# Kernel optimization log

Hardware: AMD Instinct MI355X
Metric: run time of the kernel (lower is better)

The kernel has to match this reference:

```python
import math, functools
import jax, jax.numpy as jnp
from jax import lax

D_MODEL = 1024
BATCH = 8
SEQ = 2048
DEPTH = 1
DEC_BATCH = 32
DEC_SEQ = 8
PAST_LEN = 8192
PAGE_SIZE = 128

N_HEADS = 8
N_KV_HEADS = 2
HEAD_DIM = 64
GROUP = N_HEADS // N_KV_HEADS
ATTN_WIDTH = N_HEADS * HEAD_DIM
KV_WIDTH = N_KV_HEADS * HEAD_DIM
ATTN_SCALE = HEAD_DIM ** -0.5
N_IDX_HEADS = 4
IDX_DIM = 64
IDX_SCALE = (IDX_DIM * N_IDX_HEADS) ** -0.5
TOPK_MAX = 256
Q_BLOCK = 128
N_BUCKETS = 32
MAX_DISTANCE = 128
D_CONV = 512
CONV_WIDTH = 3
N_KEYS = 128
N_EXPERTS = N_KEYS * N_KEYS
PEER_HEADS = 8
PEER_KEY_DIM = 128
PEER_HALF = PEER_KEY_DIM // 2
PEER_TOPK_HALF = 16
PEER_TOPK = 16
PEER_BLOCK = 128
DN_ALPHA = (2 * DEPTH) ** 0.25
DN_BETA = (8 * DEPTH) ** -0.25
LN_EPS = 1e-5
MIX_WIDTHS = (ATTN_WIDTH, KV_WIDTH, KV_WIDTH, N_IDX_HEADS * IDX_DIM, N_IDX_HEADS, IDX_DIM,
              D_CONV, D_CONV, D_CONV, D_MODEL, D_MODEL)
D_MIX_IN = sum(MIX_WIDTHS)


def layer_norm(x, g, b):
    xf = x.astype(jnp.float32)
    mu = jnp.mean(xf, axis=-1, keepdims=True)
    var = jnp.mean(jnp.square(xf - mu), axis=-1, keepdims=True)
    return ((xf - mu) * lax.rsqrt(var + LN_EPS)).astype(x.dtype) * g + b


def split_columns(proj):
    parts, start = [], 0
    for w in MIX_WIDTHS:
        parts.append(proj[..., start:start + w])
        start += w
    return parts


def t5_bucket(dist):
    n = jnp.maximum(dist, 0)
    max_exact = N_BUCKETS // 2
    nf = jnp.maximum(n, 1).astype(jnp.float32)
    large = max_exact + (jnp.log(nf / max_exact) / math.log(MAX_DISTANCE / max_exact)
                         * (N_BUCKETS - max_exact)).astype(jnp.int32)
    large = jnp.minimum(large, N_BUCKETS - 1)
    return jnp.where(n < max_exact, n, large)


def indexer_scores(qi, wi, ki, q_pos, k_pos):
    dots = jnp.einsum('bqhd,bld->bqhl', qi, ki).astype(jnp.float32)
    s = jnp.einsum('bqhl,bqh->bql', jax.nn.relu(dots), wi.astype(jnp.float32)) * IDX_SCALE
    mask = k_pos[None, :] <= q_pos[:, None]
    return jnp.where(mask[None], s, -jnp.inf)


def sparse_attend(q, kg, vg, q_pos, sel, rel_bias):
    logits = jnp.einsum('bqgrd,bqkgd->bqgrk', q, kg).astype(jnp.float32) * ATTN_SCALE
    dist = q_pos[None, :, None] - sel
    bias = rel_bias[t5_bucket(dist)]
    bias = bias.reshape(*sel.shape, N_KV_HEADS, GROUP).transpose(0, 1, 3, 4, 2)
    logits = jnp.where((dist >= 0)[:, :, None, None, :], logits + bias.astype(jnp.float32), -jnp.inf)
    p = jax.nn.softmax(logits, axis=-1).astype(vg.dtype)
    o = jnp.einsum('bqgrk,bqkgd->bqgrd', p, vg)
    return o.reshape(o.shape[0], o.shape[1], ATTN_WIDTH)


def attn_prompt(q, k, v, qi, wi, ki, rel_bias):
    B, S = q.shape[0], q.shape[1]
    n_sel = min(TOPK_MAX, S // 4)
    nblk = S // Q_BLOCK
    k_pos = jnp.arange(S)

    def block(args):
        qb, qib, wib, q_pos = args
        scores = indexer_scores(qib, wib, ki, q_pos, k_pos)
        _, sel = lax.top_k(scores, n_sel)
        kg = jax.vmap(lambda kk, ii: kk[ii])(k, sel)
        vg = jax.vmap(lambda vv, ii: vv[ii])(v, sel)
        return sparse_attend(qb, kg, vg, q_pos, sel, rel_bias)

    def to_blocks(a):
        return jnp.swapaxes(a.reshape(B, nblk, Q_BLOCK, *a.shape[2:]), 0, 1)

    pos = jnp.arange(S).reshape(nblk, Q_BLOCK)
    out = lax.map(block, (to_blocks(q), to_blocks(qi), to_blocks(wi), pos))
    return jnp.swapaxes(out, 0, 1).reshape(B, S, ATTN_WIDTH)


def gather_paged(pool, page_table, new_rows, sel):
    B, T, K = sel.shape
    past = page_table.shape[1] * PAGE_SIZE
    is_past = sel < past
    p = jnp.minimum(sel, past - 1)
    phys = jnp.take_along_axis(page_table, (p // PAGE_SIZE).reshape(B, T * K), axis=1).reshape(B, T, K)
    from_past = pool[phys, p % PAGE_SIZE]
    j = jnp.clip(sel - past, 0, new_rows.shape[1] - 1)
    from_new = jax.vmap(lambda n, i: n[i])(new_rows, j)
    return jnp.where(is_past[..., None, None], from_past, from_new)


def attn_sample(q, k_new, v_new, qi, wi, ki_new, cache_k, cache_v, cache_ki, page_table, rel_bias):
    B, T = q.shape[0], q.shape[1]
    past = page_table.shape[1] * PAGE_SIZE
    L = past + T
    n_sel = min(TOPK_MAX, L // 4)
    ki_past = cache_ki[page_table].reshape(B, past, IDX_DIM)
    ki_all = jnp.concatenate([ki_past, ki_new], axis=1)
    q_pos = past + jnp.arange(T)
    scores = indexer_scores(qi, wi, ki_all, q_pos, jnp.arange(L))
    _, sel = lax.top_k(scores, n_sel)
    kg = gather_paged(cache_k, page_table, k_new, sel)
    vg = gather_paged(cache_v, page_table, v_new, sel)
    return sparse_attend(q, kg, vg, q_pos, sel, rel_bias)


def short_conv(bg, cg, xin, prev, conv_w, conv_b):
    u = cg * xin
    up = jnp.concatenate([prev, u], axis=1)
    T = u.shape[1]
    y = conv_b + sum(up[:, j:j + T] * conv_w[j] for j in range(CONV_WIDTH))
    return bg * y, up[:, up.shape[1] - (CONV_WIDTH - 1):]


def peer_ffn(h, wq, k1, k2, u_tab, v_tab):
    lead = h.shape[:-1]
    hf = h.reshape(-1, D_MODEL)
    n = hf.shape[0]
    hf = jnp.pad(hf, ((0, (-n) % PEER_BLOCK), (0, 0)))

    def block(hb):
        q = (hb @ wq).reshape(-1, PEER_HEADS, 2, PEER_HALF)
        s1 = jnp.einsum('nhd,kd->nhk', q[:, :, 0], k1).astype(jnp.float32)
        s2 = jnp.einsum('nhd,kd->nhk', q[:, :, 1], k2).astype(jnp.float32)
        v1, i1 = lax.top_k(s1, PEER_TOPK_HALF)
        v2, i2 = lax.top_k(s2, PEER_TOPK_HALF)
        cand = (v1[..., :, None] + v2[..., None, :]).reshape(*v1.shape[:-1], -1)
        cidx = (i1[..., :, None] * N_KEYS + i2[..., None, :]).reshape(*i1.shape[:-1], -1)
        sv, si = lax.top_k(cand, PEER_TOPK)
        eidx = jnp.take_along_axis(cidx, si, axis=-1)
        g = jax.nn.softmax(sv, axis=-1)
        a = jnp.einsum('nd,nhkd->nhk', hb, u_tab[eidx])
        act = (jax.nn.gelu(a.astype(jnp.float32)) * g).astype(hb.dtype)
        return jnp.einsum('nhk,nhkd->nd', act, v_tab[eidx])

    out = lax.map(block, hf.reshape(-1, PEER_BLOCK, D_MODEL))
    return out.reshape(-1, D_MODEL)[:n].reshape(*lead, D_MODEL)


def decoder_layer(x, c, prev_conv, attn_fn, w_ada, b_ada, w_in, conv_w, conv_b, w_o_attn, w_o_conv,
                  w_out, ln1_g, ln1_b, ln2_g, ln2_b, peer_wq, peer_k1, peer_k2, peer_u, peer_v):
    B, T = x.shape[0], x.shape[1]
    mod = (c @ w_ada + b_ada)[:, None, :]
    sh1, sc1, g1, sh2, sc2, g2 = jnp.split(mod, 6, axis=-1)
    h = x * (1 + sc1) + sh1
    q, k, v, qi, wi, ki, bg, cg, xin, ga, gb = split_columns(h @ w_in)
    q = q.reshape(B, T, N_KV_HEADS, GROUP, HEAD_DIM)
    k = k.reshape(B, T, N_KV_HEADS, HEAD_DIM)
    v = v.reshape(B, T, N_KV_HEADS, HEAD_DIM)
    qi = qi.reshape(B, T, N_IDX_HEADS, IDX_DIM)
    o_attn = attn_fn(q, k, v, qi, wi, ki)
    o_conv, conv_state = short_conv(bg, cg, xin, prev_conv, conv_w, conv_b)
    merged = jax.nn.sigmoid(ga) * (o_attn @ w_o_attn) + jax.nn.sigmoid(gb) * (o_conv @ w_o_conv)
    x = layer_norm(DN_ALPHA * x + g1 * (merged @ w_out), ln1_g, ln1_b)
    h2 = x * (1 + sc2) + sh2
    x = layer_norm(DN_ALPHA * x + g2 * peer_ffn(h2, peer_wq, peer_k1, peer_k2, peer_u, peer_v), ln2_g, ln2_b)
    return x, k, v, ki, conv_state


def setup_inputs(seed: int = 0) -> dict:
    key = jax.random.key(seed)
    ks = jax.random.split(key, 32)
    f32 = jnp.float32

    def nrm(k, shape, s=1.0):
        return jax.random.normal(k, shape, f32) * s

    n_pages = PAST_LEN // PAGE_SIZE
    n_used = DEC_BATCH * n_pages
    n_pool = n_used + max(1, n_used // 4)
    page_table = jax.random.permutation(ks[0], n_pool)[:n_used].reshape(DEC_BATCH, n_pages).astype(jnp.int32)
    return {
        "x_prompt": nrm(ks[1], (BATCH, SEQ, D_MODEL)),
        "x_sample": nrm(ks[2], (DEC_BATCH, DEC_SEQ, D_MODEL)),
        "c_prompt": nrm(ks[3], (BATCH, D_MODEL)),
        "c_sample": nrm(ks[4], (DEC_BATCH, D_MODEL)),
        "cache_k": nrm(ks[5], (DEPTH, n_pool, PAGE_SIZE, N_KV_HEADS, HEAD_DIM)),
        "cache_v": nrm(ks[6], (DEPTH, n_pool, PAGE_SIZE, N_KV_HEADS, HEAD_DIM)),
        "cache_kidx": nrm(ks[7], (DEPTH, n_pool, PAGE_SIZE, IDX_DIM)),
        "state_conv": nrm(ks[8], (DEPTH, DEC_BATCH, CONV_WIDTH - 1, D_CONV)),
        "page_table": page_table,
        "rel_bias": nrm(ks[9], (N_BUCKETS, N_HEADS), 0.5),
        "w_ada": nrm(ks[10], (DEPTH, D_MODEL, 6 * D_MODEL), 0.5 * D_MODEL ** -0.5),
        "b_ada": nrm(ks[11], (DEPTH, 6 * D_MODEL), 0.01),
        "w_in": nrm(ks[12], (DEPTH, D_MODEL, D_MIX_IN), D_MODEL ** -0.5),
        "conv_w": nrm(ks[13], (DEPTH, CONV_WIDTH, D_CONV), CONV_WIDTH ** -0.5),
        "conv_b": nrm(ks[14], (DEPTH, D_CONV), 0.01),
        "w_o_attn": nrm(ks[15], (DEPTH, ATTN_WIDTH, D_MODEL), DN_BETA * ATTN_WIDTH ** -0.5),
        "w_o_conv": nrm(ks[16], (DEPTH, D_CONV, D_MODEL), DN_BETA * D_CONV ** -0.5),
        "w_out": nrm(ks[17], (DEPTH, D_MODEL, D_MODEL), DN_BETA * D_MODEL ** -0.5),
        "ln1_g": 1.0 + nrm(ks[18], (DEPTH, D_MODEL), 0.02),
        "ln1_b": nrm(ks[19], (DEPTH, D_MODEL), 0.02),
        "ln2_g": 1.0 + nrm(ks[20], (DEPTH, D_MODEL), 0.02),
        "ln2_b": nrm(ks[21], (DEPTH, D_MODEL), 0.02),
        "peer_wq": nrm(ks[22], (DEPTH, D_MODEL, PEER_HEADS * PEER_KEY_DIM), D_MODEL ** -0.5),
        "peer_k1": nrm(ks[23], (DEPTH, N_KEYS, PEER_HALF), PEER_HALF ** -0.5),
        "peer_k2": nrm(ks[24], (DEPTH, N_KEYS, PEER_HALF), PEER_HALF ** -0.5),
        "peer_u": nrm(ks[25], (DEPTH, N_EXPERTS, D_MODEL), D_MODEL ** -0.5),
        "peer_v": nrm(ks[26], (DEPTH, N_EXPERTS, D_MODEL), DN_BETA * (PEER_HEADS * PEER_TOPK) ** -0.5),
    }


def reference(x_prompt, x_sample, c_prompt, c_sample, cache_k, cache_v, cache_kidx, state_conv, page_table,
              rel_bias, w_ada, b_ada, w_in, conv_w, conv_b, w_o_attn, w_o_conv, w_out, ln1_g, ln1_b,
              ln2_g, ln2_b, peer_wq, peer_k1, peer_k2, peer_u, peer_v):
    xp, xs = x_prompt, x_sample
    kp_l, vp_l, kip_l, cp_l, ks_l, vs_l, kis_l, cs_l = [], [], [], [], [], [], [], []
    for l in range(DEPTH):
        lw = (w_ada[l], b_ada[l], w_in[l], conv_w[l], conv_b[l], w_o_attn[l], w_o_conv[l], w_out[l],
              ln1_g[l], ln1_b[l], ln2_g[l], ln2_b[l], peer_wq[l], peer_k1[l], peer_k2[l], peer_u[l], peer_v[l])
        prev0 = jnp.zeros((xp.shape[0], CONV_WIDTH - 1, D_CONV), xp.dtype)
        fn_p = functools.partial(attn_prompt, rel_bias=rel_bias)
# ... rest of the reference not shown
```

## Files before the change

kernel.hip:

```cpp
#include <hip/hip_runtime.h>
#include <cstdio>
#include <cstdint>

#ifndef N_LAUNCHES
#define N_LAUNCHES 1
#endif

typedef unsigned short bf16_t;
typedef short bf16x8 __attribute__((ext_vector_type(8)));
typedef float f32x4 __attribute__((ext_vector_type(4)));
typedef float f32x16 __attribute__((ext_vector_type(16)));
typedef unsigned u32x4 __attribute__((ext_vector_type(4)));
typedef unsigned u32x2 __attribute__((ext_vector_type(2)));
#define LAS __attribute__((address_space(3)))

constexpr int D = 1024, NB_P = 8, SEQ = 2048, NB_S = 32, TS = 8, PAST = 8192, PAGE = 128, NPAGES = 64;
constexpr int NTP = NB_P * SEQ;
constexpr int NTS = NB_S * TS;
constexpr int NT = NTP + NTS;
constexpr int NMIX = 4676, NMIXP = 4736;
constexpr int C_Q = 0, C_K = 512, C_V = 640, C_QI = 768, C_KI = 1024, C_BG = 1088, C_CG = 1600, C_XIN = 2112, C_GA = 2624, C_GB = 3648, C_WI = 4672;
constexpr int NSEL = 256;
constexpr float ATTN_SCALE = 0.125f, IDX_SCALE = 0.0625f;
constexpr float DN_ALPHA = 1.189207115002721f, LN_EPS = 1e-5f;
// ... 1261 lines not shown
                    for (int e = 0; e < 8; ++e) u[d][e] = 0.f;
                }
            }
            float y[8];
#pragma unroll
            for (int e = 0; e < 8; ++e) {
                const float yy = cbv[e] + cw0[e] * u[2][e] + cw1[e] * u[1][e] + cw2[e] * u[0][e];
                const float bgv = (e & 1) ? bfhi(bg[e >> 1]) : bflo(bg[e >> 1]);
                y[e] = bgv * yy;
            }
            *(u32x4*)(F.OCONV + (size_t)m * 512 + c0) = (u32x4){cvt_pk_bf16(y[0], y[1]), cvt_pk_bf16(y[2], y[3]), cvt_pk_bf16(y[4], y[5]), cvt_pk_bf16(y[6], y[7])};
            if (t >= T_ - 2) {
                float* o = (m < NTP ? F.out + O_CP : F.out + O_CS) + ((size_t)bsm * 2 + (t - (T_ - 2))) * 512 + c0;
                const int rowi = (m < NTP) ? bsm * 2 + (t - (T_ - 2)) : 2 * NB_P + bsm * 2 + (t - (T_ - 2));
                const float* cx = (const float*)(F.ws + WS_CGX) + (size_t)rowi * 1024 + c0;
                const f32x4 ca = *(const f32x4*)cx, cb2 = *(const f32x4*)(cx + 4), xa = *(const f32x4*)(cx + 512), xb = *(const f32x4*)(cx + 516);
                *(f32x4*)o = ca * xa; *(f32x4*)(o + 4) = cb2 * xb;
            }
        }
    }
}

#define P5_EPI(A1, A2) { \
            const f32x4 va = ACC4(A1), vc = ACC4(A2); \
            const u32x2 ga = *(const u32x2*)(F.PROJ + (size_t)m * NMIXP + C_GA + n), gb = *(const u32x2*)(F.PROJ + (size_t)m * NMIXP + C_GB + n); \
            f32x4 o; \
            o[0] = sigmoidf_(bflo(ga[0])) * va[0] + sigmoidf_(bflo(gb[0])) * vc[0]; \
            o[1] = sigmoidf_(bfhi(ga[0])) * va[1] + sigmoidf_(bfhi(gb[0])) * vc[1]; \
            o[2] = sigmoidf_(bflo(ga[1])) * va[2] + sigmoidf_(bflo(gb[1])) * vc[2]; \
            o[3] = sigmoidf_(bfhi(ga[1])) * va[3] + sigmoidf_(bfhi(gb[1])) * vc[3]; \
            *(u32x2*)(F.MERGED + (size_t)m * D + n) = pk4(o); }
struct P5aBody {
    const Frame* Fp;
    __device__ __forceinline__ void operator()(int m, int n, const f32x4 v) const { *(u32x2*)(Fp->MERGED + (size_t)m * D + n) = pk4(v); }
};
struct P5bBody {
    const Frame* Fp;
    __device__ __forceinline__ void operator()(int m, int n, const f32x4 v) const {
        const Frame& F = *Fp;
        const u32x2 ga = *(const u32x2*)(F.PROJ + (size_t)m * NMIXP + C_GA + n), gb = *(const u32x2*)(F.PROJ + (size_t)m * NMIXP + C_GB + n);
        const u32x2 pa = *(const u32x2*)(F.MERGED + (size_t)m * D + n);
        const f32x4 o = (f32x4){sigmoidf_(bflo(ga[0])) * bflo(pa[0]) + sigmoidf_(bflo(gb[0])) * v[0], sigmoidf_(bfhi(ga[0])) * bfhi(pa[0]) + sigmoidf_(bfhi(gb[0])) * v[1],
                                sigmoidf_(bflo(ga[1])) * bflo(pa[1]) + sigmoidf_(bflo(gb[1])) * v[2], sigmoidf_(bfhi(ga[1])) * bfhi(pa[1]) + sigmoidf_(bfhi(gb[1])) * v[3]};
        *(u32x2*)(F.MERGED + (size_t)m * D + n) = pk4(o);
    }
};
__device__ __forceinline__ void p5_gemm_merge(const Frame& F) {
    {
        pg8::StaticOrder S; S.init(NTP, D, F.G, F.bid);
        { pg8::Gemm g{F.OATT, F.WOA, NTP, D, 512}; pg8::EpiRC<P5aBody> E{P5aBody{&F}}; pg8::gemm_phase<pg8::EpiRC<P5aBody>, pg8::StaticOrder, true, true>(F.lds, g, S, E); }
        asm volatile("s_waitcnt vmcnt(0)" ::: "memory"); __syncthreads();
        { pg8::Gemm g{F.OCONV, F.WOC, NTP, D, 512}; pg8::EpiRC<P5bBody> E{P5bBody{&F}}; pg8::gemm_phase<pg8::EpiRC<P5bBody>, pg8::StaticOrder, true, true>(F.lds, g, S, E); }
    }
    for (int sl = F.bid; sl < NTS / 8 * (D / BN); sl += F.G) {
        const int m0 = NTP + (sl >> 3) * 8, n0 = (sl & 7) * BN;
        f32x16 s1[1][1], s2[1][1];
        gemm_slice8(F, s1, F.OATT, 512, F.WOA, 512, 512, m0, n0);
        gemm_slice8(F, s2, F.OCONV, 512, F.WOC, 512, 512, m0, n0);
        SLICE_EPI_LOOP(P5_EPI(s1, s2))
    }
}
#define P6_EPI(A1) { \
            const f32x4 v = ACC4(A1); \
            const f32x4 xv = *(const f32x4*)(x_row(F, m) + n); \
            const f32x4 g1 = *(const f32x4*)(F.MOD + (size_t)mod_row(m) * 6144 + 2048 + n); \
            *(f32x4*)(F.T1 + (size_t)m * D + n) = xv * DN_ALPHA + g1 * v; }
struct P6Body {
    const Frame* Fp;
    __device__ __forceinline__ void operator()(int m, int n, const f32x4 v) const {
        const Frame& F = *Fp;
        const f32x4 xv = *(const f32x4*)(F.x_p + (size_t)m * D + n);
        const f32x4 g1 = *(const f32x4*)(F.MOD + (size_t)(m >> 11) * 6144 + 2048 + n);
        *(f32x4*)(F.T1 + (size_t)m * D + n) = xv * DN_ALPHA + g1 * v;
    }
};
__device__ __forceinline__ void p6_gemm_out(const Frame& F) {
    {
        pg8::Gemm g{F.MERGED, F.WOUT, NTP, D, D}; pg8::StaticOrder S; S.init(NTP, D, F.G, F.bid);
        pg8::EpiRC<P6Body> E{P6Body{&F}}; pg8::gemm_phase<pg8::EpiRC<P6Body>, pg8::StaticOrder, true, true>(F.lds, g, S, E);
    }
    for (int sl = F.bid; sl < NTS / 8 * (D / BN); sl += F.G) {
        const int m0 = NTP + (sl >> 3) * 8, n0 = (sl & 7) * BN;
        f32x16 s1[1][1];
        gemm_slice8(F, s1, F.MERGED, D, F.WOUT, D, D, m0, n0);
        SLICE_EPI_LOOP(P6_EPI(s1))
    }
}
__device__ __forceinline__ void p7_ln1(const Frame& F) {
    f32x4 lg[4], lb[4];
#pragma unroll
    for (int i = 0; i < 4; ++i) { const int e = (i >> 1) * 512 + F.lane * 8 + (i & 1) * 4; lg[i] = *(const f32x4*)(F.ln1_g + e); lb[i] = *(const f32x4*)(F.ln1_b + e); }
    const int stride = F.G * 8;
    f32x4 vn[4], scn[4], shn[4];
    {
        const int m = F.bid * 8 + F.wave; const float* mr = F.MOD + (size_t)mod_row(m < NT ? m : 0) * 6144;
#pragma unroll
        for (int i = 0; i < 4; ++i) { const int e = (i >> 1) * 512 + F.lane * 8 + (i & 1) * 4; vn[i] = *(const f32x4*)(F.T1 + (size_t)(m < NT ? m : 0) * D + e); scn[i] = *(const f32x4*)(mr + 4096 + e); shn[i] = *(const f32x4*)(mr + 3072 + e); }
    }
    for (int m = F.bid * 8 + F.wave; m < NT; m += stride) {
        float* tr = F.T1 + (size_t)m * D;
        f32x4 v[4], sc2[4], sh2[4]; float s = 0.f;
#pragma unroll
        for (int i = 0; i < 4; ++i) { v[i] = vn[i]; sc2[i] = scn[i]; sh2[i] = shn[i]; s += v[i][0] + v[i][1] + v[i][2] + v[i][3]; }
        {
            const int mn = (m + stride < NT) ? m + stride : m; const float* mrn = F.MOD + (size_t)mod_row(mn) * 6144;
#pragma unroll
            for (int i = 0; i < 4; ++i) { const int e = (i >> 1) * 512 + F.lane * 8 + (i & 1) * 4; vn[i] = *(const f32x4*)(F.T1 + (size_t)mn * D + e); scn[i] = *(const f32x4*)(mrn + 4096 + e); shn[i] = *(const f32x4*)(mrn + 3072 + e); }
        }
        const float mean = wave_sum(s) * (1.f / D);
        float q = 0.f;
#pragma unroll
        for (int i = 0; i < 4; ++i) { v[i] = v[i] - mean; q += v[i][0] * v[i][0] + v[i][1] * v[i][1] + v[i][2] * v[i][2] + v[i][3] * v[i][3]; }
        const float rstd = rsqrtf(wave_sum(q) * (1.f / D) + LN_EPS);
        f32x4 hv[2][2];
#pragma unroll
        for (int hlf = 0; hlf < 2; ++hlf) {
            const int e = hlf * 512 + F.lane * 8;
            f32x4 a = v[2 * hlf] * rstd * lg[2 * hlf] + lb[2 * hlf];
            f32x4 b = v[2 * hlf + 1] * rstd * lg[2 * hlf + 1] + lb[2 * hlf + 1];
            *(f32x4*)(tr + e) = a; *(f32x4*)(tr + e + 4) = b;
            const f32x4 ha = a * (sc2[2 * hlf] + 1.f) + sh2[2 * hlf];
            const f32x4 hb = b * (sc2[2 * hlf + 1] + 1.f) + sh2[2 * hlf + 1];
            *(u32x4*)(F.H2 + (size_t)m * D + e) = (u32x4){cvt_pk_bf16(ha[0], ha[1]), cvt_pk_bf16(ha[2], ha[3]), cvt_pk_bf16(hb[0], hb[1]), cvt_pk_bf16(hb[2], hb[3])};
            hv[hlf][0] = ha; hv[hlf][1] = hb;
        }
        float am = 0.f;
#pragma unroll
        for (int i = 0; i < 2; ++i)
#pragma unroll
            for (int j = 0; j < 2; ++j)
#pragma unroll
                for (int e = 0; e < 4; ++e) am = fmaxf(am, fabsf(hv[i][j][e]));
        am = wave_max(am);
        const float sc = am > 0.f ? 224.f / am : 1.f;
#pragma unroll
        for (int hlf = 0; hlf < 2; ++hlf) {
            int w0 = 0, w1 = 0;
            w0 = __builtin_amdgcn_cvt_pk_fp8_f32(hv[hlf][0][0] * sc, hv[hlf][0][1] * sc, w0, false); w0 = __builtin_amdgcn_cvt_pk_fp8_f32(hv[hlf][0][2] * sc, hv[hlf][0][3] * sc, w0, true);
            w1 = __builtin_amdgcn_cvt_pk_fp8_f32(hv[hlf][1][0] * sc, hv[hlf][1][1] * sc, w1, false); w1 = __builtin_amdgcn_cvt_pk_fp8_f32(hv[hlf][1][2] * sc, hv[hlf][1][3] * sc, w1, true);
            *(u32x2*)(F.ws + WS_H8 + (size_t)m * D + hlf * 512 + F.lane * 8) = (u32x2){(unsigned)w0, (unsigned)w1};
        }
        if (F.lane == 0) ((float*)(F.ws + WS_SH))[m] = am > 0.f ? am * (1.f / 224.f) : 1.f;
    }
}
struct P8Body {
    const Frame* Fp;
    __device__ __forceinline__ void operator()(int m, int n, const f32x4 v) const { *(u32x2*)(Fp->QP + (size_t)m * D + n) = pk4(v); }
};
__device__ __forceinline__ void p8_gemm_q(const Frame& F) {
    {
        pg8::Gemm g{F.H2, F.WQ, NTP, D, D}; pg8::StaticOrder S; S.init(NTP, D, F.G, F.bid);
        pg8::EpiRC<P8Body> E{P8Body{&F}}; pg8::gemm_phase<pg8::EpiRC<P8Body>, pg8::StaticOrder, true, true>(F.lds, g, S, E);
    }
    for (int sl = F.bid; sl < NTS / 8 * (D / BN); sl += F.G) {
        const int m0 = NTP + (sl >> 3) * 8, n0 = (sl & 7) * BN;
        f32x16 s1[1][1];
        gemm_slice8(F, s1, F.H2, D, F.WQ, D, D, m0, n0);
        SLICE_EPI_LOOP({ *(u32x2*)(F.QP + (size_t)m * D + n) = pk4(ACC4(s1)); })
    }
}
__device__ __forceinline__ void p9_row_top16(LAS float* row, LAS float* TV, LAS unsigned char* TI, int slot) {
    float gm[16];
#pragma unroll
    for (int gidx = 0; gidx < 16; ++gidx) {
        float m = row[gidx * 8];
#pragma unroll
        for (int k = 1; k < 8; ++k) m = fmaxf(m, row[gidx * 8 + k]);
        gm[gidx] = m;
    }
#pragma unroll 1
    for (int p = 0; p < 16; ++p) {
        float best = gm[0]; int bg = 0;
#pragma unroll
        for (int gidx = 1; gidx < 16; ++gidx) { const bool gt = gm[gidx] > best; best = gt ? gm[gidx] : best; bg = gt ? gidx : bg; }
        float v[8];
#pragma unroll
        for (int k = 0; k < 8; ++k) v[k] = row[bg * 8 + k];
        int bk = 7;
#pragma unroll
        for (int k = 6; k >= 0; --k) bk = (v[k] == best) ? k : bk;
        float nm = -INFINITY;
#pragma unroll
        for (int k = 0; k < 8; ++k) nm = fmaxf(nm, (k == bk) ? -INFINITY : v[k]);
        row[bg * 8 + bk] = -INFINITY;
#pragma unroll
        for (int gidx = 0; gidx < 16; ++gidx) gm[gidx] = (gidx == bg) ? nm : gm[gidx];
        TV[slot * 17 + p] = best; TI[slot * 17 + p] = (unsigned char)(bg * 8 + bk);
    }
}
__device__ __forceinline__ void p9_pair_top16(const Frame& F, LAS const float* TV, LAS const unsigned char* TI, int r1, int r2, int tok, int head) {
    float c[16];
    { const float v20 = TV[r2];
#pragma unroll
      for (int i = 0; i < 16; ++i) c[i] = TV[r1 + i] + v20; }
    unsigned long long ptrs = 0ull;
    float sv[16]; int se[16];
#pragma unroll
    for (int p = 0; p < 16; ++p) {
        float best = c[0]; int bi = 0;
#pragma unroll
        for (int i = 1; i < 16; ++i) { const bool gt = c[i] > best; best = gt ? c[i] : best; bi = gt ? i : bi; }
        const int bj = (int)((ptrs >> (4 * bi)) & 15ull);
        sv[p] = best; se[p] = (int)TI[r1 + bi] * 128 + (int)TI[r2 + bj];
        const float nv = (bj < 15) ? TV[r1 + bi] + TV[r2 + bj + 1] : -INFINITY;
        ptrs += (bj < 15) ? (1ull << (4 * bi)) : 0ull;
#pragma unroll
        for (int i = 0; i < 16; ++i) c[i] = (i == bi) ? nv : c[i];
    }
    const float mx0 = sv[0]; float den = 0.f;
#pragma unroll
    for (int p = 0; p < 16; ++p) { sv[p] = __expf(sv[p] - mx0); den += sv[p]; }
    const float dinv = 1.f / den;
    int* eo = F.EIDX + (size_t)tok * NEXP_SEL + head * 16; float* go = F.GW + (size_t)tok * NEXP_SEL + head * 16;
#pragma unroll
    for (int p = 0; p < 16; ++p) { eo[p] = se[p]; go[p] = sv[p] * dinv; }
}
constexpr int PR_ROW = 129, PR_ROWS = 256 + 4;
__device__ __forceinline__ void p9_route(const Frame& F) {
    LAS float* SC = (LAS float*)F.lds;
    LAS float* TV = (LAS float*)(F.lds + PR_ROWS * PR_ROW * 4);
    LAS unsigned char* TI = (LAS unsigned char*)(F.lds + PR_ROWS * PR_ROW * 4 + PR_ROWS * 17 * 4);
    const int lane = F.lane, r = lane & 31, h = lane >> 5;
    const int nunits = (NTP / 32) * 2;
    bf16x8 AkR[4][4];
    {
        const bf16_t* KK = (F.wave & 1) ? F.K2 : F.K1;
#pragma unroll
        for (int kt = 0; kt < 4; ++kt)
#pragma unroll
            for (int s = 0; s < 4; ++s) AkR[kt][s] = *(const bf16x8*)(KK + (size_t)(kt * 32 + r) * 64 + s * 16 + h * 8);
    }
    int k = 0;
    for (int it = F.bid; it < nunits; it += F.G, ++k) {
        const int tok0 = (it >> 1) * 32, hg = it & 1;
        const int ts = NTP + F.bid + F.G * (k >> 2), kh = k & 3;
        const bool has_s = ts < NT;
        __syncthreads();
        {
            const int head = hg * 4 + (F.wave >> 1), half = F.wave & 1;
            bf16x8 Bq[4], Bs[4];
#pragma unroll
            for (int s = 0; s < 4; ++s) Bq[s] = *(const bf16x8*)(F.QP + (size_t)(tok0 + r) * D + head * 128 + half * 64 + s * 16 + h * 8);
            const bool swave = has_s && F.wave < 4;
            if (swave) {
#pragma unroll
                for (int s = 0; s < 4; ++s) Bs[s] = *(const bf16x8*)(F.QP + (size_t)ts * D + (2 * kh + (F.wave >> 1)) * 128 + half * 64 + s * 16 + h * 8);
            }
#pragma unroll
            for (int kt = 0; kt < 4; ++kt) {
                f32x16 c, cs;
#pragma unroll
                for (int e = 0; e < 16; ++e) { c[e] = 0.f; cs[e] = 0.f; }
#pragma unroll
                for (int s = 0; s < 4; ++s) {
                    c = __builtin_amdgcn_mfma_f32_32x32x16_bf16(AkR[kt][s], Bq[s], c, 0, 0, 0);
                    if (swave) cs = __builtin_amdgcn_mfma_f32_32x32x16_bf16(AkR[kt][s], Bs[s], cs, 0, 0, 0);
                }
#pragma unroll
                for (int e = 0; e < 16; ++e) { const int key = kt * 32 + (e & 3) + 8 * (e >> 2) + 4 * h; SC[(F.wave * 32 + r) * PR_ROW + key] = c[e]; }
                if (swave && r == 0) {
#pragma unroll
                    for (int e = 0; e < 16; ++e) { const int key = kt * 32 + (e & 3) + 8 * (e >> 2) + 4 * h; SC[(256 + F.wave) * PR_ROW + key] = cs[e]; }
                }
            }
        }
        __syncthreads();
        if (F.tid < 256 || (has_s && F.tid < 260)) p9_row_top16(SC + F.tid * PR_ROW, TV, TI, F.tid);
        if (F.wave >= 5) { const int j = F.bid + F.G * (k * 8 + (F.wave - 5)); if (j < CVT_CHUNKS) peer_cvt_rows4(F, j < CVT_CHUNKS / 2, (j & (CVT_CHUNKS / 2 - 1)) * 4); }
        __syncthreads();
        if (F.wave >= 3) { const int j = F.bid + F.G * (k * 8 + 3 + (F.wave - 3)); if (j < CVT_CHUNKS) peer_cvt_rows4(F, j < CVT_CHUNKS / 2, (j & (CVT_CHUNKS / 2 - 1)) * 4); }
        if (F.tid < 128) {
            const int tk = F.tid >> 2, hs = F.tid & 3;
            const int r1 = (hs * 64 + tk) * 17;
            p9_pair_top16(F, TV, TI, r1, r1 + 32 * 17, tok0 + tk, hg * 4 + hs);
        } else if (has_s && F.tid < 130) {
            const int hs = F.tid - 128;
            const int r1 = (256 + hs * 2) * 17;
            p9_pair_top16(F, TV, TI, r1, r1 + 17, ts, 2 * kh + hs);
        }
    }
    for (int i = k * 8 + F.wave; F.bid + F.G * i < CVT_CHUNKS; i += 8) { const int j = F.bid + F.G * i; peer_cvt_rows4(F, j < CVT_CHUNKS / 2, (j & (CVT_CHUNKS / 2 - 1)) * 4); }
}

constexpr int TPW = 65, PAIRS_MAX = 9 * 128, PK = 4;
constexpr int P10_HROW = 1024 + 64;
constexpr int P10_H = 0;
constexpr int P10_SH = 32 * P10_HROW;
constexpr int P10_HIST = P10_SH + 128;
constexpr int P10_LIST = P10_HIST + 8 * 128 * 4;
typedef int i32x8 __attribute__((ext_vector_type(8)));
typedef __bf16 bf16x2v __attribute__((ext_vector_type(2)));
typedef short s16x4 __attribute__((ext_vector_type(4)));
__device__ __forceinline__ unsigned bf2u(bf16x2v v) { unsigned r; __builtin_memcpy(&r, &v, 4); return r; }
__device__ __forceinline__ void p10_peer(const Frame& F) {
    const int lane = F.lane, w = F.wave;
    unsigned char* ws = F.ws;
    const unsigned char* PU8 = ws + WS_PU8; const unsigned char* PV8 = ws + WS_PV8;
    const float* SU = (const float*)(ws + WS_SU); const float* SV = (const float*)(ws + WS_SV);
    const unsigned char* H8 = ws + WS_H8; const float* SH = (const float*)(ws + WS_SH);
  for (int blk = F.bid; blk < NT / TPW; blk += F.G) {
    const int tok0 = blk * TPW;
    LAS float* SHl = (LAS float*)(F.lds + P10_SH);
    LAS unsigned* SE = (LAS unsigned*)(F.lds + P10_LIST) + w * 1024; LAS float* SG = (LAS float*)(SE + 512);
    const int ntok = (w == 0) ? 9 : 8;
    const int r16 = lane & 15, q4 = lane >> 4;
#pragma unroll 1
    for (int pass = 0; pass < 3; ++pass) {
        const int kbase = pass * PK, nk = (ntok - kbase < PK) ? (ntok - kbase > 0 ? ntok - kbase : 0) : PK, npairs = nk * 128;
        __syncthreads();
        for (int c = F.tid; c < 32 * 64; c += NTHREADS) {
            const int row = c >> 6, tl = 32 * pass + row;
            if (tl < TPW) *(LAS u32x4*)(F.lds + P10_H + row * P10_HROW + (c & 63) * 16) = *(const u32x4*)(H8 + (size_t)(tok0 + tl) * D + (size_t)(c & 63) * 16);
        }
        if (F.tid < 32 && 32 * pass + F.tid < TPW) SHl[F.tid] = SH[tok0 + 32 * pass + F.tid];
        __syncthreads();
        if (nk <= 0) continue;
#pragma unroll
        for (int i = 0; i < 8; ++i) {
            const int p = lane + 64 * i;
            if (p < npairs) {
                const size_t gi_ = (size_t)(tok0 + w + 8 * (kbase + (p >> 7))) * NEXP_SEL + (p & 127);
                SE[p] = (unsigned)F.EIDX[gi_]; SG[p] = F.GW[gi_];
            }
        }
        asm volatile("s_waitcnt vmcnt(0) lgkmcnt(0)" ::: "memory");
        __builtin_amdgcn_wave_barrier();
        f32x4 acc[4][4];
#pragma unroll
        for (int k = 0; k < 4; ++k)
#pragma unroll
            for (int q = 0; q < 4; ++q) acc[k][q] = (f32x4){0.f, 0.f, 0.f, 0.f};
        const int ngr = npairs >> 4;
        const unsigned char* up = PU8 + q4 * 16;
        const int voff = lane * 8;
        const unsigned am0 = (lane & 3) == 0 ? 0x0000ffffu : ((lane & 3) == 1 ? 0xffff0000u : 0u);
        const unsigned am1 = (lane & 3) == 2 ? 0x0000ffffu : ((lane & 3) == 3 ? 0xffff0000u : 0u);
        u32x4 U[8]; u32x2 V[16]; float suv = 0.f, svv = 0.f;
#pragma unroll
        for (int t = 0; t < 8; ++t) U[t] = (u32x4){0u, 0u, 0u, 0u};
#pragma unroll
        for (int k = 0; k < 16; ++k) V[k] = (u32x2){0u, 0u};
#define P10_LOAD_U(WR) { const int er_ = (WR) & 16383; const unsigned char* ua_ = up + (size_t)er_ * 512; const float* sa_ = SU + er_; const float* sb_ = SV + er_; \
            asm volatile("global_load_dwordx4 %0, %1, off" : "+v"(U[0]) : "v"(ua_)); \
            asm volatile("global_load_dwordx4 %0, %1, off offset:64" : "+v"(U[1]) : "v"(ua_)); \
            asm volatile("global_load_dwordx4 %0, %1, off offset:128" : "+v"(U[2]) : "v"(ua_)); \
            asm volatile("global_load_dwordx4 %0, %1, off offset:192" : "+v"(U[3]) : "v"(ua_)); \
            asm volatile("global_load_dwordx4 %0, %1, off offset:256" : "+v"(U[4]) : "v"(ua_)); \
            asm volatile("global_load_dwordx4 %0, %1, off offset:320" : "+v"(U[5]) : "v"(ua_)); \
            asm volatile("global_load_dwordx4 %0, %1, off offset:384" : "+v"(U[6]) : "v"(ua_)); \
            asm volatile("global_load_dwordx4 %0, %1, off offset:448" : "+v"(U[7]) : "v"(ua_)); \
            asm volatile("global_load_dword %0, %1, off" : "+v"(suv) : "v"(sa_)); \
            asm volatile("global_load_dword %0, %1, off" : "+v"(svv) : "v"(sb_)); }
#define P10_LOAD_V(K, WR) { const unsigned char* ra_ = PV8 + (size_t)(__builtin_amdgcn_readlane((WR), (K)) & 16383) * 512; \
            asm volatile("global_load_dwordx2 %0, %1, %2" : "+v"(V[K]) : "v"(voff), "s"(ra_)); }
        int wr = (int)SE[r16]; float gr = SG[r16];
        P10_LOAD_U(wr)
        P10_LOAD_V(0, wr) P10_LOAD_V(1, wr) P10_LOAD_V(2, wr) P10_LOAD_V(3, wr) P10_LOAD_V(4, wr) P10_LOAD_V(5, wr) P10_LOAD_V(6, wr) P10_LOAD_V(7, wr)
        P10_LOAD_V(8, wr) P10_LOAD_V(9, wr) P10_LOAD_V(10, wr) P10_LOAD_V(11, wr) P10_LOAD_V(12, wr) P10_LOAD_V(13, wr) P10_LOAD_V(14, wr) P10_LOAD_V(15, wr)
#define P10_VQ(Q) { const unsigned b0_ = bf2u(__builtin_amdgcn_cvt_scalef32_pk_bf16_fp4(vv[(Q) >> 1], 1.0f, 2 * ((Q) & 1))); \
                    const unsigned b1_ = bf2u(__builtin_amdgcn_cvt_scalef32_pk_bf16_fp4(vv[(Q) >> 1], 1.0f, 2 * ((Q) & 1) + 1)); \
                    const u32x2 bb_ = {b0_, b1_}; s16x4 Bop_; __builtin_memcpy(&Bop_, &bb_, 8); \
                    acc[slot][Q] = __builtin_amdgcn_mfma_f32_4x4x4bf16_1k(Aop, Bop_, acc[slot][Q], 0, 0, 0); }
#define P10_VPAIR(K) { const float actk = __int_as_float(__builtin_amdgcn_readlane(actv, 16 * ((K) >> 2) + (K))); \
                       const unsigned wb_ = cvt_pk_bf16(actk, actk); \
                       const u32x2 ab_ = {wb_ & am0, wb_ & am1}; s16x4 Aop; __builtin_memcpy(&Aop, &ab_, 8); \
                       asm volatile("s_waitcnt vmcnt(25)" : "+v"(V[K])); \
                       const u32x2 vv = V[K]; \
                       P10_VQ(0) P10_VQ(1) P10_VQ(2) P10_VQ(3) \
                       P10_LOAD_V(K, wrn) }
#pragma unroll
        for (int slot = 0; slot < 4; ++slot) {
            if (slot >= nk) continue;
            LAS const unsigned char* hr0 = F.lds + P10_H + (w + 8 * slot) * P10_HROW + q4 * 16;
            const float shv = SHl[w + 8 * slot];
#pragma unroll 1
            for (int g8 = 0; g8 < 8; ++g8) {
                const int gi = slot * 8 + g8;
                const int gn = (gi + 1 < ngr) ? gi + 1 : 0;
                const int wrn = (int)SE[gn * 16 + r16]; const float grn = SG[gn * 16 + r16];
                LAS const unsigned char* hr = hr0;
                asm volatile("" : "+v"(hr));
                asm volatile("s_waitcnt vmcnt(16)" : "+v"(U[0]), "+v"(U[1]), "+v"(U[2]), "+v"(U[3]), "+v"(U[4]), "+v"(U[5]), "+v"(U[6]), "+v"(U[7]), "+v"(suv), "+v"(svv));
                f32x4 C0 = {0.f, 0.f, 0.f, 0.f}, C1 = {0.f, 0.f, 0.f, 0.f};
#pragma unroll
                for (int t = 0; t < 8; ++t) {
                    const u32x4 h0 = *(LAS const u32x4*)(hr + t * 128), h1 = *(LAS const u32x4*)(hr + t * 128 + 64);
                    const i32x8 Aop = {(int)h0[0], (int)h0[1], (int)h0[2], (int)h0[3], (int)h1[0], (int)h1[1], (int)h1[2], (int)h1[3]};
                    const i32x8 Bop = {(int)U[t][0], (int)U[t][1], (int)U[t][2], (int)U[t][3], 0, 0, 0, 0};
                    if (t & 1) C1 = __builtin_amdgcn_mfma_scale_f32_16x16x128_f8f6f4(Aop, Bop, C1, 0, 4, 0, 0x7f7f7f7f, 0, 0x7f7f7f7f);
                    else       C0 = __builtin_amdgcn_mfma_scale_f32_16x16x128_f8f6f4(Aop, Bop, C0, 0, 4, 0, 0x7f7f7f7f, 0, 0x7f7f7f7f);
                }
                C0 = C0 + C1;
                const int rsel = lane & 3;
                const float dv = (rsel == 0 ? C0[0] : (rsel == 1 ? C0[1] : (rsel == 2 ? C0[2] : C0[3]))) * (suv * shv);
                const int actv = __float_as_int(gelu_tanh(dv) * (gr * svv));
                P10_LOAD_U(wrn)
                P10_VPAIR(0) P10_VPAIR(1) P10_VPAIR(2) P10_VPAIR(3) P10_VPAIR(4) P10_VPAIR(5) P10_VPAIR(6) P10_VPAIR(7)
                P10_VPAIR(8) P10_VPAIR(9) P10_VPAIR(10) P10_VPAIR(11) P10_VPAIR(12) P10_VPAIR(13) P10_VPAIR(14) P10_VPAIR(15)
                wr = wrn; gr = grn;
            }
        }
#undef P10_VPAIR
#undef P10_VQ
        asm volatile("s_waitcnt vmcnt(0)" : "+v"(U[0]), "+v"(U[1]), "+v"(U[2]), "+v"(U[3]), "+v"(U[4]), "+v"(U[5]), "+v"(U[6]), "+v"(U[7]), "+v"(suv), "+v"(svv),
                     "+v"(V[0]), "+v"(V[1]), "+v"(V[2]), "+v"(V[3]), "+v"(V[4]), "+v"(V[5]), "+v"(V[6]), "+v"(V[7]),
                     "+v"(V[8]), "+v"(V[9]), "+v"(V[10]), "+v"(V[11]), "+v"(V[12]), "+v"(V[13]), "+v"(V[14]), "+v"(V[15]));
#undef P10_LOAD_U
#undef P10_LOAD_V
        float x1v[PK][16];
#pragma unroll
        for (int k = 0; k < PK; ++k) {
            const int m = tok0 + w + 8 * (kbase + (k < nk ? k : 0));
#pragma unroll
            for (int c = 0; c < 16; ++c) x1v[k][c] = F.T1[(size_t)m * D + c * 64 + lane];
        }
#pragma unroll
        for (int k = 0; k < PK; ++k) {
            if (k >= nk) continue;
            const int m = tok0 + w + 8 * (kbase + k);
            const float* mr = F.MOD + (size_t)mod_row(m) * 6144 + 5120;
            float tv[16]; float s = 0.f;
#pragma unroll
            for (int c = 0; c < 16; ++c) { const float t = x1v[k][c] * DN_ALPHA + mr[c * 64 + lane] * acc[k][c >> 2][c & 3]; tv[c] = t; s += t; }
            const float mean = wave_sum(s) * (1.f / D);
            float q = 0.f;
#pragma unroll
            for (int c = 0; c < 16; ++c) { tv[c] -= mean; q += tv[c] * tv[c]; }
            const float rstd = rsqrtf(wave_sum(q) * (1.f / D) + LN_EPS);
            float* yo = (m < NTP) ? F.out + O_YP + (size_t)m * D : F.out + O_YS + (size_t)(m - NTP) * D;
#pragma unroll
            for (int c = 0; c < 16; ++c) yo[c * 64 + lane] = tv[c] * rstd * F.ln2_g[c * 64 + lane] + F.ln2_b[c * 64 + lane];
        }
    }
  }
}

constexpr int N_PHASES = 11;
__global__ void __launch_bounds__(NTHREADS, 2) fwd_kernel(Args args) {
    extern __shared__ __attribute__((aligned(16))) unsigned char lds_raw[];
    Frame F;
    F.lds = (LAS unsigned char*)lds_raw;
    F.tid = threadIdx.x; F.lane = F.tid & 63; F.wave = __builtin_amdgcn_readfirstlane(F.tid >> 6); F.G = gridDim.x; F.bid = blockIdx.x;
    F.x_p = (const float*)args.in[0]; F.x_s = (const float*)args.in[1]; F.c_p = (const float*)args.in[2]; F.c_s = (const float*)args.in[3];
    F.cache_k = (const float*)args.in[4]; F.cache_v = (const float*)args.in[5]; F.cache_ki = (const float*)args.in[6]; F.state_conv = (const float*)args.in[7];
    F.page_table = (const int*)args.in[8]; F.rel_bias = (const float*)args.in[9]; F.w_ada = (const float*)args.in[10]; F.b_ada = (const float*)args.in[11];
    F.w_in = (const float*)args.in[12]; F.conv_w = (const float*)args.in[13]; F.conv_b = (const float*)args.in[14]; F.w_o_attn = (const float*)args.in[15];
    F.w_o_conv = (const float*)args.in[16]; F.w_out = (const float*)args.in[17]; F.ln1_g = (const float*)args.in[18]; F.ln1_b = (const float*)args.in[19];
    F.ln2_g = (const float*)args.in[20]; F.ln2_b = (const float*)args.in[21]; F.peer_wq = (const float*)args.in[22]; F.peer_k1 = (const float*)args.in[23];
    F.peer_k2 = (const float*)args.in[24]; F.peer_u = (const float*)args.in[25]; F.peer_v = (const float*)args.in[26];
    F.out = args.out;
    unsigned char* ws = args.ws; F.ws = ws;
    F.MOD = (float*)(ws + WS_MOD); F.WIN = (bf16_t*)(ws + WS_WIN); F.WOA = (bf16_t*)(ws + WS_WOA); F.WOC = (bf16_t*)(ws + WS_WOC);
    F.WOUT = (bf16_t*)(ws + WS_WOUT); F.WQ = (bf16_t*)(ws + WS_WQ); F.K1 = (bf16_t*)(ws + WS_K1); F.K2 = (bf16_t*)(ws + WS_K2);
    F.PU = (bf16_t*)(ws + WS_PU); F.PV = (bf16_t*)(ws + WS_PV); F.H1 = (bf16_t*)(ws + WS_H1); F.PROJ = (bf16_t*)(ws + WS_PROJ);
    F.WI = (float*)(ws + WS_WI); F.SEL = (int*)(ws + WS_SEL); F.OATT = (bf16_t*)(ws + WS_OATT); F.OCONV = (bf16_t*)(ws + WS_OCONV);
    F.MERGED = (bf16_t*)(ws + WS_MERGED); F.T1 = (float*)(ws + WS_T1); F.H2 = (bf16_t*)(ws + WS_H2); F.QP = (bf16_t*)(ws + WS_QP);
    F.EIDX = (int*)(ws + WS_EIDX); F.GW = (float*)(ws + WS_GW);
    volatile LAS unsigned* misc = (volatile LAS unsigned*)(F.lds + LDS_MISC);
    if (F.tid < 16) misc[F.tid] = 0u;
    __syncthreads();
    XcdBarrier bar; bar.bar = (unsigned*)(ws + WS_CTL); bar.x = 0; bar.st = misc;
    const int lo = args.ph_lo, hi = args.ph_hi;
    if (hi - lo > 1) bar = xcd_barrier_post((unsigned*)(ws + WS_CTL), misc);
#define IN(k) (lo <= (k) && (k) < hi)
#define SEAM(k) do { if (IN(k) && IN((k) + 1)) xcd_barrier(bar); } while (0)
    if (IN(0)) p0_prologue(F);       SEAM(0);
    if (IN(1)) p1_modulate(F);       SEAM(1);
    if (IN(2)) p2_gemm_in(F);        SEAM(2);
    if (IN(3)) p3_index(F);          SEAM(3);
    if (IN(4)) p4_attention(F);      SEAM(4);
    if (IN(5)) p5_gemm_merge(F);     SEAM(5);
    if (IN(6)) p6_gemm_out(F);       SEAM(6);
    if (IN(7)) p7_ln1(F);            SEAM(7);
    if (IN(8)) p8_gemm_q(F);         SEAM(8);
    if (IN(9)) p9_route(F);          SEAM(9);
    if (IN(10)) p10_peer(F);
#undef IN
#undef SEAM
}

extern "C" void kernel_launch(void* const* d_in, const int* in_sizes, int n_in, void* d_out, int out_size, void* d_ws, size_t ws_size, hipStream_t stream) {
    static int grid = 0;
    if (grid == 0) {
        if (n_in != 27 || (size_t)out_size != O_END || ws_size < WS_END) { fprintf(stderr, "kernel_launch: unexpected shapes (n_in %d out %d ws %zu)\n", n_in, out_size, ws_size); grid = -1; return; }
        int dev = 0, cus = 0;
        if (hipGetDevice(&dev) != hipSuccess || hipDeviceGetAttribute(&cus, hipDeviceAttributeMultiprocessorCount, dev) != hipSuccess) { grid = -1; return; }
        if (hipFuncSetAttribute((const void*)fwd_kernel, hipFuncAttributeMaxDynamicSharedMemorySize, LDS_BYTES) != hipSuccess) { fprintf(stderr, "kernel_launch: hipFuncSetAttribute failed\n"); grid = -1; return; }
        (void)hipGetLastError();
        grid = cus < 256 ? cus : 256;
    }
    if (grid < 0) return;
    (void)hipMemsetAsync((char*)d_ws + WS_CTL, 0, CTL_ZERO_BYTES, stream);
    Args a{};
    for (int i = 0; i < 27; ++i) a.in[i] = d_in[i];
    a.out = (float*)d_out; a.ws = (unsigned char*)d_ws;
#if N_LAUNCHES == 1
    a.ph_lo = 0; a.ph_hi = N_PHASES;
    hipLaunchKernelGGL(fwd_kernel, dim3(grid), dim3(NTHREADS), LDS_BYTES, stream, a);
#else
    for (int p = 0; p < N_PHASES; ++p) { a.ph_lo = p; a.ph_hi = p + 1; hipLaunchKernelGGL(fwd_kernel, dim3(grid), dim3(NTHREADS), LDS_BYTES, stream, a); }
#endif
}
```

Baseline: 1.201 ms.

## Split leftover 65th PEER token across all waves instead of wave 0's third pass

Each block handles 65 tokens across 8 waves, so wave 0 needed a third pass just for its ninth token while the others sat idle. The two-pass loop now covers 64 tokens, and the 65th token is handled by all 8 waves together. Each wave computes 16 of the selected experts with MFMA and writes partial outputs to LDS, and wave 0 reduces them and applies the residual LayerNorm. This removes the serial tail pass at the cost of extra block-wide syncs and a cross-wave LDS reduction.

```diff
diff --git a/kernel.hip b/kernel.hip
--- a/kernel.hip
+++ b/kernel.hip
@@ -1587,10 +1587,10 @@
     const int tok0 = blk * TPW;
     LAS float* SHl = (LAS float*)(F.lds + P10_SH);
     LAS unsigned* SE = (LAS unsigned*)(F.lds + P10_LIST) + w * 1024; LAS float* SG = (LAS float*)(SE + 512);
-    const int ntok = (w == 0) ? 9 : 8;
+    const int ntok = 8;
     const int r16 = lane & 15, q4 = lane >> 4;
 #pragma unroll 1
-    for (int pass = 0; pass < 3; ++pass) {
+    for (int pass = 0; pass < 2; ++pass) {
         const int kbase = pass * PK, nk = (ntok - kbase < PK) ? (ntok - kbase > 0 ? ntok - kbase : 0) : PK, npairs = nk * 128;
         __syncthreads();
         for (int c = F.tid; c < 32 * 64; c += NTHREADS) {
@@ -1717,6 +1717,79 @@
             for (int c = 0; c < 16; ++c) yo[c * 64 + lane] = tv[c] * rstd * F.ln2_g[c * 64 + lane] + F.ln2_b[c * 64 + lane];
         }
     }
+    {
+        const int tok = tok0 + 64;
+        LAS float* PART = (LAS float*)(F.lds + P10_LIST);
+        __syncthreads();
+        if (F.tid < 64) *(LAS u32x4*)(F.lds + P10_H + F.tid * 16) = *(const u32x4*)(H8 + (size_t)tok * D + (size_t)F.tid * 16);
+        __syncthreads();
+        const float shx = SH[tok];
+        const int wrx = F.EIDX[(size_t)tok * NEXP_SEL + 16 * w + r16]; const float grx = F.GW[(size_t)tok * NEXP_SEL + 16 * w + r16];
+        u32x4 Ux[8]; u32x2 Vx[16];
+        const unsigned char* upx = PU8 + (size_t)wrx * 512 + q4 * 16;
+#pragma unroll
+        for (int t = 0; t < 8; ++t) Ux[t] = *(const u32x4*)(upx + t * 64);
+        const float sux = SU[wrx], svx = SV[wrx];
+#pragma unroll
+        for (int k = 0; k < 16; ++k) Vx[k] = *(const u32x2*)(PV8 + (size_t)__builtin_amdgcn_readlane(wrx, k) * 512 + lane * 8);
+        LAS const unsigned char* hrx = F.lds + P10_H + q4 * 16;
+        f32x4 C0 = {0.f, 0.f, 0.f, 0.f}, C1 = {0.f, 0.f, 0.f, 0.f};
+#pragma unroll
+        for (int t = 0; t < 8; ++t) {
+            const u32x4 h0 = *(LAS const u32x4*)(hrx + t * 128), h1 = *(LAS const u32x4*)(hrx + t * 128 + 64);
+            const i32x8 Aop = {(int)h0[0], (int)h0[1], (int)h0[2], (int)h0[3], (int)h1[0], (int)h1[1], (int)h1[2], (int)h1[3]};
+            const i32x8 Bop = {(int)Ux[t][0], (int)Ux[t][1], (int)Ux[t][2], (int)Ux[t][3], 0, 0, 0, 0};
+            if (t & 1) C1 = __builtin_amdgcn_mfma_scale_f32_16x16x128_f8f6f4(Aop, Bop, C1, 0, 4, 0, 0x7f7f7f7f, 0, 0x7f7f7f7f);
+            else       C0 = __builtin_amdgcn_mfma_scale_f32_16x16x128_f8f6f4(Aop, Bop, C0, 0, 4, 0, 0x7f7f7f7f, 0, 0x7f7f7f7f);
+        }
+        C0 = C0 + C1;
+        const int rselx = lane & 3;
+        const float dvx = (rselx == 0 ? C0[0] : (rselx == 1 ? C0[1] : (rselx == 2 ? C0[2] : C0[3]))) * (sux * shx);
+        const int actx = __float_as_int(gelu_tanh(dvx) * (grx * svx));
+        const unsigned amx0 = (lane & 3) == 0 ? 0x0000ffffu : ((lane & 3) == 1 ? 0xffff0000u : 0u);
+        const unsigned amx1 = (lane & 3) == 2 ? 0x0000ffffu : ((lane & 3) == 3 ? 0xffff0000u : 0u);
+        f32x4 ax[4];
+#pragma unroll
+        for (int q = 0; q < 4; ++q) ax[q] = (f32x4){0.f, 0.f, 0.f, 0.f};
+#define P10_XQ(Q) { const unsigned b0_ = bf2u(__builtin_amdgcn_cvt_scalef32_pk_bf16_fp4(vv[(Q) >> 1], 1.0f, 2 * ((Q) & 1))); \
+                    const unsigned b1_ = bf2u(__builtin_amdgcn_cvt_scalef32_pk_bf16_fp4(vv[(Q) >> 1], 1.0f, 2 * ((Q) & 1) + 1)); \
+                    const u32x2 bb_ = {b0_, b1_}; s16x4 Bop_; __builtin_memcpy(&Bop_, &bb_, 8); \
+                    ax[Q] = __builtin_amdgcn_mfma_f32_4x4x4bf16_1k(Aop, Bop_, ax[Q], 0, 0, 0); }
+#pragma unroll
+        for (int k = 0; k < 16; ++k) {
+            const float actk = __int_as_float(__builtin_amdgcn_readlane(actx, 16 * (k >> 2) + k));
+            const unsigned wb_ = cvt_pk_bf16(actk, actk);
+            const u32x2 ab_ = {wb_ & amx0, wb_ & amx1}; s16x4 Aop; __builtin_memcpy(&Aop, &ab_, 8);
+            const u32x2 vv = Vx[k];
+            P10_XQ(0) P10_XQ(1) P10_XQ(2) P10_XQ(3)
+        }
+#undef P10_XQ
+#pragma unroll
+        for (int q = 0; q < 4; ++q)
+#pragma unroll
+            for (int i = 0; i < 4; ++i) PART[w * 1024 + (4 * q + i) * 64 + lane] = ax[q][i];
+        __syncthreads();
+        if (w == 0) {
+            const int m = tok;
+            const float* mr = F.MOD + (size_t)mod_row(m) * 6144 + 5120;
+            float tv[16]; float s_ = 0.f;
+#pragma unroll
+            for (int c = 0; c < 16; ++c) {
+                float pe = 0.f;
+#pragma unroll
+                for (int ww = 0; ww < 8; ++ww) pe += PART[ww * 1024 + c * 64 + lane];
+                const float t = F.T1[(size_t)m * D + c * 64 + lane] * DN_ALPHA + mr[c * 64 + lane] * pe; tv[c] = t; s_ += t;
+            }
+            const float mean = wave_sum(s_) * (1.f / D);
+            float q_ = 0.f;
+#pragma unroll
+            for (int c = 0; c < 16; ++c) { tv[c] -= mean; q_ += tv[c] * tv[c]; }
+            const float rstd = rsqrtf(wave_sum(q_) * (1.f / D) + LN_EPS);
+            float* yo = (m < NTP) ? F.out + O_YP + (size_t)m * D : F.out + O_YS + (size_t)(m - NTP) * D;
+#pragma unroll
+            for (int c = 0; c < 16; ++c) yo[c * 64 + lane] = tv[c] * rstd * F.ln2_g[c * 64 + lane] + F.ln2_b[c * 64 + lane];
+        }
+    }
   }
 }
 
```

After: 1.191 ms. About the same (-0.8%).
